# Optimization experiments

Hardware: AMD Instinct MI355X
Metric: run time of the kernel (lower is better)

Reference implementation:

```python
"""Hybrid decoder trunk: parallel gMLP chunked spatial gating and an RG-LRU recurrence, merged by sigmoid gates, followed by a convolutional gated FFN.

Input  x: (BATCH, SEQ, D_MODEL) float32.
Output  : (BATCH, SEQ, D_MODEL) = final RMSNorm of the residual stream after DEPTH layers.
Each layer:
  h = RMSNorm(x)
  [u | v | x_r | y_r | gA | gB] = h @ W_in            (one combined projection)
  A: y_a = gelu(u) * (tril(W_s) @_chunk LN(gelu(v)) + b_s), with 128-position chunks and 8 head groups
  B: y_b = RG-LRU(causal_conv4(x_r)) * gelu(y_r), with 16 block-diagonal heads
  x += (sigmoid(gA) * (y_a @ P_A) + sigmoid(gB) * (y_b @ P_B)) @ W_out
  x += W_down(gelu(c_g) * c_v), where [c_g | c_v] = causal_conv3(RMSNorm(x) @ W_up)
"""
import jax, jax.numpy as jnp
from jax import lax

D_MODEL = 4096
BATCH = 4
SEQ = 2048
DEPTH = 1

SG_WIDTH = 2048
SG_GROUPS = 8
SG_GROUP_DIM = SG_WIDTH // SG_GROUPS
CHUNK = 128
LRU_WIDTH = 4096
LRU_HEADS = 16
LRU_HEAD_DIM = LRU_WIDTH // LRU_HEADS
LRU_CONV = 4
LRU_C = 8.0
FFN_WIDTH = 3 * D_MODEL
FFN_CONV = 3
EPS = 1e-6
IN_SPLITS = [SG_WIDTH, 2 * SG_WIDTH, 2 * SG_WIDTH + LRU_WIDTH, 2 * SG_WIDTH + 2 * LRU_WIDTH,
             2 * SG_WIDTH + 2 * LRU_WIDTH + D_MODEL]
IN_COLS = 2 * SG_WIDTH + 2 * LRU_WIDTH + 2 * D_MODEL


def rmsnorm(x, g):
    xf = x.astype(jnp.float32)
    var = jnp.mean(xf * xf, axis=-1, keepdims=True)
    return (xf * lax.rsqrt(var + EPS) * g.astype(jnp.float32)).astype(x.dtype)


def layernorm(x, g, b):
    xf = x.astype(jnp.float32)
    mu = jnp.mean(xf, axis=-1, keepdims=True)
    xc = xf - mu
    var = jnp.mean(xc * xc, axis=-1, keepdims=True)
    return (xc * lax.rsqrt(var + EPS) * g.astype(jnp.float32) + b.astype(jnp.float32)).astype(x.dtype)


def causal_dwconv(x, w, b):
    K = w.shape[0]
    S = x.shape[1]
    xp = jnp.pad(x, ((0, 0), (K - 1, 0), (0, 0)))
    w = w.astype(x.dtype)
    out = xp[:, 0:S] * w[0]
    for k in range(1, K):
        out = out + xp[:, k:k + S] * w[k]
    return out + b.astype(x.dtype)


def spatial_gating(u, v, ln_g, ln_b, w_s, b_s):
    B, S, _ = u.shape
    vn = layernorm(v, ln_g, ln_b).reshape(B, S // CHUNK, CHUNK, SG_GROUPS, SG_GROUP_DIM)
    mask = jnp.tril(jnp.ones((CHUNK, CHUNK), dtype=bool))
    w = jnp.where(mask, w_s, 0.0).astype(vn.dtype)
    mixed = jnp.einsum('gts,bcsgd->bctgd', w, vn) + b_s.T.astype(vn.dtype)[:, :, None]
    return u * mixed.reshape(B, S, SG_WIDTH)


def rg_lru(x, w_a, b_a, w_x, b_x, lam):
    B, S, W = x.shape
    xf = x.astype(jnp.float32)
    xh = xf.reshape(B, S, LRU_HEADS, LRU_HEAD_DIM)
    rec_gate = jax.nn.sigmoid(jnp.einsum('bshi,hij->bshj', xh, w_a.astype(jnp.float32)).reshape(B, S, W)
                              + b_a.astype(jnp.float32))
    in_gate = jax.nn.sigmoid(jnp.einsum('bshi,hij->bshj', xh, w_x.astype(jnp.float32)).reshape(B, S, W)
                             + b_x.astype(jnp.float32))
    log_a = -LRU_C * rec_gate * jax.nn.softplus(-lam.astype(jnp.float32))
    a = jnp.exp(log_a)
    gated_x = jnp.sqrt(-jnp.expm1(2.0 * log_a)) * (in_gate * xf)

    def combine(left, right):
        a1, b1 = left
        a2, b2 = right
        return a1 * a2, a2 * b1 + b2

    _, h = lax.associative_scan(combine, (a, gated_x), axis=1)
    return h.astype(x.dtype)


def hybrid_layer(x, g_mix, w_in, sg_ln_g, sg_ln_b, sg_w, sg_b, lru_conv_w, lru_conv_b,
                 lru_wa, lru_ba, lru_wx, lru_bx, lru_lam, p_sg, p_lru, w_out,
                 g_ffn, w_up, ffn_conv_w, ffn_conv_b, w_down):
    h = rmsnorm(x, g_mix)
    proj = h @ w_in.astype(h.dtype)
    z_u, z_v, x_r, y_r, gate_a, gate_b = jnp.split(proj, IN_SPLITS, axis=-1)
    y_a = spatial_gating(jax.nn.gelu(z_u), jax.nn.gelu(z_v), sg_ln_g, sg_ln_b, sg_w, sg_b)
    x_r = causal_dwconv(x_r, lru_conv_w, lru_conv_b)
    y_b = rg_lru(x_r, lru_wa, lru_ba, lru_wx, lru_bx, lru_lam) * jax.nn.gelu(y_r)
    merged = (jax.nn.sigmoid(gate_a) * (y_a @ p_sg.astype(y_a.dtype))
              + jax.nn.sigmoid(gate_b) * (y_b @ p_lru.astype(y_b.dtype)))
    x = x + merged @ w_out.astype(merged.dtype)
    h = rmsnorm(x, g_ffn)
    up = causal_dwconv(h @ w_up.astype(h.dtype), ffn_conv_w, ffn_conv_b)
    c_gate, c_val = jnp.split(up, 2, axis=-1)
    x = x + (jax.nn.gelu(c_gate) * c_val) @ w_down.astype(up.dtype)
    return x


def setup_inputs(seed: int = 0) -> dict:
    key = jax.random.key(seed)
    ks = jax.random.split(key, 24)
    f32 = jnp.float32
    L = DEPTH

    def nrm(k, shape, scale):
        return jax.random.normal(k, shape, f32) * scale

    a0 = jax.random.uniform(ks[14], (L, LRU_WIDTH), f32, 0.9, 0.999)
    p = a0 ** (1.0 / LRU_C)
    lru_lam = jnp.log(p) - jnp.log1p(-p)
    return {
        "x": nrm(ks[0], (BATCH, SEQ, D_MODEL), 1.0),
        "g_mix": 1.0 + nrm(ks[1], (L, D_MODEL), 0.02),
        "w_in": nrm(ks[2], (L, D_MODEL, IN_COLS), D_MODEL ** -0.5),
        "sg_ln_g": 1.0 + nrm(ks[3], (L, SG_WIDTH), 0.02),
        "sg_ln_b": nrm(ks[4], (L, SG_WIDTH), 0.02),
        "sg_w": nrm(ks[5], (L, SG_GROUPS, CHUNK, CHUNK), CHUNK ** -0.5),
        "sg_b": 1.0 + nrm(ks[6], (L, SG_GROUPS, CHUNK), 0.02),
        "lru_conv_w": nrm(ks[7], (L, LRU_CONV, LRU_WIDTH), LRU_CONV ** -0.5),
        "lru_conv_b": nrm(ks[8], (L, LRU_WIDTH), 0.02),
        "lru_wa": nrm(ks[9], (L, LRU_HEADS, LRU_HEAD_DIM, LRU_HEAD_DIM), LRU_HEAD_DIM ** -0.5),
        "lru_ba": nrm(ks[10], (L, LRU_WIDTH), 0.02),
        "lru_wx": nrm(ks[11], (L, LRU_HEADS, LRU_HEAD_DIM, LRU_HEAD_DIM), LRU_HEAD_DIM ** -0.5),
        "lru_bx": nrm(ks[12], (L, LRU_WIDTH), 0.02),
        "lru_lam": lru_lam,
        "p_sg": nrm(ks[15], (L, SG_WIDTH, D_MODEL), SG_WIDTH ** -0.5),
        "p_lru": nrm(ks[16], (L, LRU_WIDTH, D_MODEL), LRU_WIDTH ** -0.5),
        "w_out": nrm(ks[17], (L, D_MODEL, D_MODEL), D_MODEL ** -0.5),
        "g_ffn": 1.0 + nrm(ks[18], (L, D_MODEL), 0.02),
        "w_up": nrm(ks[19], (L, D_MODEL, 2 * FFN_WIDTH), D_MODEL ** -0.5),
        "ffn_conv_w": nrm(ks[20], (L, FFN_CONV, 2 * FFN_WIDTH), FFN_CONV ** -0.5),
        "ffn_conv_b": nrm(ks[21], (L, 2 * FFN_WIDTH), 0.02),
        "w_down": nrm(ks[22], (L, FFN_WIDTH, D_MODEL), FFN_WIDTH ** -0.5),
        "g_final": 1.0 + nrm(ks[23], (D_MODEL,), 0.02),
    }


def reference(x, g_mix, w_in, sg_ln_g, sg_ln_b, sg_w, sg_b, lru_conv_w, lru_conv_b,
              lru_wa, lru_ba, lru_wx, lru_bx, lru_lam, p_sg, p_lru, w_out,
              g_ffn, w_up, ffn_conv_w, ffn_conv_b, w_down, g_final):
    for l in range(DEPTH):
        x = hybrid_layer(x, g_mix[l], w_in[l], sg_ln_g[l], sg_ln_b[l], sg_w[l], sg_b[l],
                         lru_conv_w[l], lru_conv_b[l], lru_wa[l], lru_ba[l], lru_wx[l], lru_bx[l],
                         lru_lam[l], p_sg[l], p_lru[l], w_out[l], g_ffn[l], w_up[l],
                         ffn_conv_w[l], ffn_conv_b[l], w_down[l])
    return rmsnorm(x, g_final)
```

## Files before the change

kernel.hip:

```cpp
#include <hip/hip_runtime.h>
#include <cstdio>
#include <cstdint>

#ifndef MK_N_LAUNCHES
#define MK_N_LAUNCHES 1
#endif

namespace pg8 {
#define PG8_LAS __attribute__((address_space(3)))
typedef unsigned short bf16_t;
typedef short bf16x8 __attribute__((ext_vector_type(8)));
typedef float f32x4 __attribute__((ext_vector_type(4)));
typedef unsigned u32x4 __attribute__((ext_vector_type(4)));
typedef unsigned u32x2 __attribute__((ext_vector_type(2)));
constexpr int BM = 256, BK = 64, HALF = 128, HTB = HALF * BK * 2  , STAGE_BYTES = 8 * HTB, NXCD = 8, WGM = 8;

__host__ __device__ __forceinline__ int lds_byte(int r, int c) { const int st = (r >> 4) * 2 + (c >> 5), rr = r & 15, cc = c & 31, ob = rr * 64 + cc * 2; return st * 1024 + (ob ^ (((ob >> 9) & 1) << 5)); }
__host__ __device__ __forceinline__ void stage_rc(int b, int& R, int& C) { const int st = b / 1024, sb = b % 1024, swz = sb ^ (((sb >> 9) & 1) << 5); R = (st >> 1) * 16 + swz / 64; C = (st & 1) * 32 + (swz % 64) / 2; }
__host__ __device__ __forceinline__ int perm32(int rho) { const int n = rho >> 4, i = rho & 15; return 8 * (i >> 2) + 4 * n + (i & 3); }

struct Unit { int pm, pn; };
struct Gemm { const bf16_t* A; const bf16_t* Bt; int M, N, K; };

struct StaticOrder {
    int nM, nN, nwg, G, c;
    __host__ __device__ void init(int M, int N, int G_, int c_) { nM = M / BM; nN = N / BM; nwg = nM * nN; G = G_; c = c_; }
    __host__ __device__ bool next(int i, Unit& u) const {
        const long L = (long)i * G + c; if (L >= nwg) return false;
        int wgid = (int)L; { const int q = nwg / NXCD, r = nwg % NXCD, xcd = wgid % NXCD, off = wgid / NXCD; wgid = (xcd < r ? xcd * (q + 1) : r * (q + 1) + (xcd - r) * q) + off; }
        const int nig = WGM * nN, gid = wgid / nig, fm = gid * WGM, gsz = (nM - fm) < WGM ? (nM - fm) : WGM;
        u.pm = fm + ((wgid % nig) % gsz); u.pn = (wgid % nig) / gsz; return true;
    }
    __device__ __forceinline__ void a_ready(const Unit&) const {}
    __device__ __forceinline__ void done(const Unit&) const {}
};

__device__ __forceinline__ unsigned cvt_pk_bf16(float lo, float hi) { unsigned r; asm volatile("v_cvt_pk_bf16_f32 %0, %1, %2" : "=v"(r) : "v"(lo), "v"(hi)); return r; }
__device__ __forceinline__ float bf_lo(unsigned w) { return __uint_as_float(w << 16); }
__device__ __forceinline__ float bf_hi(unsigned w) { return __uint_as_float(w & 0xffff0000u); }
__device__ __forceinline__ float sigmoid_f(float z) { return __builtin_amdgcn_rcpf(1.0f + __builtin_amdgcn_exp2f(-1.4426950409f * z)); }
__device__ __forceinline__ float gelu_tanh_f(float v) { const float z = 1.5957691216f * (v + 0.044715f * v * v * v); return v * sigmoid_f(z); }


struct EpiProj {
    static constexpr bool PERM = true, AFTER_DRAIN = false, PERMA = false;
    bf16_t *GU, *GV, *XR, *GYR, *SGA, *SGB; float *vsum, *vsq;
    __device__ __forceinline__ void operator()(const f32x4 (&acc)[2][2][4][2], const Unit& u, int wr, int wc, int fr, int fq) const {
        const int pn = u.pn; bf16_t* base; int ldc, colt, act;
        if (pn < 8)       { base = GU;  ldc = 2048; colt = pn * 256;        act = 1; }
        else if (pn < 16) { base = GV;  ldc = 2048; colt = (pn - 8) * 256;  act = 1; }
        else if (pn < 32) { base = XR;  ldc = 4096; colt = (pn - 16) * 256; act = 0; }
        else if (pn < 48) { base = GYR; ldc = 4096; colt = (pn - 32) * 256; act = 1; }
        else if (pn < 64) { base = SGA; ldc = 4096; colt = (pn - 48) * 256; act = 2; }
        else              { base = SGB; ldc = 4096; colt = (pn - 64) * 256; act = 2; }
        const bool st = (pn >= 8) && (pn < 16);
        const int row0 = u.pm * BM + wr * 64 + fr, col0 = colt + wc * 32 + 8 * fq;
#pragma unroll
        for (int ai = 0; ai < 2; ++ai)
#pragma unroll
            for (int m = 0; m < 4; ++m) { const int row = row0 + ai * HALF + m * 16; bf16_t* rowp = base + (size_t)row * ldc + col0; float s = 0.f, q = 0.f;
#pragma unroll
                for (int bj = 0; bj < 2; ++bj) { f32x4 v0 = acc[ai][bj][m][0], v1 = acc[ai][bj][m][1];
                    if (act == 1) {
#pragma unroll
                        for (int j = 0; j < 4; ++j) { v0[j] = gelu_tanh_f(v0[j]); v1[j] = gelu_tanh_f(v1[j]); } }
                    else if (act == 2) {
#pragma unroll
                        for (int j = 0; j < 4; ++j) { v0[j] = sigmoid_f(v0[j]); v1[j] = sigmoid_f(v1[j]); } }
                    if (st) {
#pragma unroll
                        for (int j = 0; j < 4; ++j) { s += v0[j] + v1[j]; q += v0[j] * v0[j] + v1[j] * v1[j]; } }
                    u32x4 w; w.x = cvt_pk_bf16(v0[0], v0[1]); w.y = cvt_pk_bf16(v0[2], v0[3]); w.z = cvt_pk_bf16(v1[0], v1[1]); w.w = cvt_pk_bf16(v1[2], v1[3]);
                    *(u32x4*)(rowp + bj * HALF) = w; }
                if (st) { s += __shfl_xor(s, 16); s += __shfl_xor(s, 32); q += __shfl_xor(q, 16); q += __shfl_xor(q, 32);
// ... 459 lines not shown
        const unsigned old = xb_add(&bar[XB_XSUB(b.x)], 1u);
        const unsigned gen = old / nloc;
        if (old + 1u == (gen + 1u) * nloc) {
            __builtin_amdgcn_fence(__ATOMIC_RELEASE, "agent");
            asm volatile("s_waitcnt vmcnt(0)" ::: "memory");
            const unsigned og = xb_add(&bar[XB_TOP], 1u);
            const unsigned tg = og / nx;
            if (og + 1u == (tg + 1u) * nx) xb_add(&bar[XB_TOPGEN], 1u);
            else XB_SPIN(xb_ld(&bar[XB_TOPGEN]) == tg, bar);
            __builtin_amdgcn_fence(__ATOMIC_ACQUIRE, "agent");
            xb_add(&bar[XB_XGEN(b.x)], 1u);
            asm volatile("s_waitcnt vmcnt(0)" ::: "memory");
        } else {
            XB_SPIN(xb_ld(&bar[XB_XGEN(b.x)]) == gen, bar);
            __builtin_amdgcn_fence(__ATOMIC_ACQUIRE, "agent");
            asm volatile("s_waitcnt vmcnt(0)" ::: "memory");
        }
    }
    __syncthreads();
}

__device__ __forceinline__ int opaque_tid() { int t = threadIdx.x; asm volatile("" : "+v"(t)); return t; }
__device__ __forceinline__ float wave_sum(float v) {
#pragma unroll
    for (int o = 1; o < 64; o <<= 1) v += __shfl_xor(v, o);
    return v;
}
__device__ __forceinline__ void tr_tile(const float* __restrict__ W, int ldw, bf16* __restrict__ WT, int ldt, int k0, int n0, int dn0, const float* __restrict__ gain, LAS unsigned* scr, int lane) {
    const int nl = (lane & 15) * 4, kq = lane >> 4;
    f32x4 v[16];
#pragma unroll
    for (int i = 0; i < 8; ++i)
#pragma unroll
        for (int h = 0; h < 2; ++h) v[2 * i + h] = *(const f32x4*)(W + (size_t)(k0 + 8 * i + 2 * kq + h) * ldw + n0 + nl);
    if (gain) {
#pragma unroll
        for (int i = 0; i < 8; ++i)
#pragma unroll
            for (int h = 0; h < 2; ++h) v[2 * i + h] *= gain[k0 + 8 * i + 2 * kq + h]; }
#pragma unroll
    for (int i = 0; i < 8; ++i)
#pragma unroll
        for (int j = 0; j < 4; ++j) scr[(nl + j) * 33 + 4 * i + kq] = cvt_pk_bf16(v[2 * i][j], v[2 * i + 1][j]);
    LDS_WAIT(); asm volatile("" ::: "memory");
    const int c = lane & 7, nr = lane >> 3;
#pragma unroll
    for (int it = 0; it < 8; ++it) { const int n = 8 * it + nr; const LAS unsigned* s = scr + n * 33 + 4 * c;
        u32x4 o; o.x = s[0]; o.y = s[1]; o.z = s[2]; o.w = s[3];
        *(u32x4*)(WT + (size_t)(dn0 + n) * ldt + k0 + 8 * c) = o; }
    LDS_WAIT(); asm volatile("" ::: "memory");
}

struct Args { const float* in[23]; float* out; unsigned char* ws; int ph_lo, ph_hi; };

__device__ __forceinline__ void p0_prologue(const Args& a, LAS unsigned char* lds, int vcu, int G) {
    const int tid = opaque_tid(), lane = tid & 63, wave = __builtin_amdgcn_readfirstlane(tid >> 6);
    unsigned char* ws = a.ws;
    LAS unsigned* scr = (LAS unsigned*)(lds + wave * 8448);
    const int gw = vcu * NWAVES + wave, NGW = G * NWAVES;
    constexpr int T_IN = (DM / 64) * (INC / 64), T_UP = (DM / 64) * (UPN / 64), T_DN = (FFW / 64) * (DM / 64), T_PA = (SGW / 64) * (DM / 64), T_PB = (LW / 64) * (DM / 64), T_WO = (DM / 64) * (DM / 64), T_G = LH * 16;
    constexpr int NT = T_IN + T_UP + T_DN + T_PA + T_PB + T_WO + 2 * T_G;
    for (int it = gw; it < NT; it += NGW) {
        int r = it;
        if (r < T_IN) { const int nb = INC / 64; tr_tile(a.in[2], INC, (bf16*)(ws + WS_WIN), DM, 64 * (r / nb), 64 * (r % nb), 64 * (r % nb), nullptr, scr, lane); continue; } r -= T_IN;
        if (r < T_UP) { const int nb = UPN / 64; const int n0 = 64 * (r % nb); const int ch = (n0 < FFW) ? n0 : n0 - FFW; const int dn0 = (ch >> 7) * 256 + (ch & 127) + ((n0 < FFW) ? 0 : 128);
          tr_tile(a.in[18], UPN, (bf16*)(ws + WS_WUP), DM, 64 * (r / nb), n0, dn0, a.in[17], scr, lane); continue; } r -= T_UP;
        if (r < T_DN) { const int nb = DM / 64; tr_tile(a.in[21], DM, (bf16*)(ws + WS_WDN), FFW, 64 * (r / nb), 64 * (r % nb), 64 * (r % nb), nullptr, scr, lane); continue; } r -= T_DN;
        if (r < T_PA) { const int nb = DM / 64; tr_tile(a.in[14], DM, (bf16*)(ws + WS_PA), LW  , 64 * (r / nb), 64 * (r % nb), 64 * (r % nb), nullptr, scr, lane); continue; } r -= T_PA;
        if (r < T_PB) { const int nb = DM / 64; tr_tile(a.in[15], DM, (bf16*)(ws + WS_PB), LW, 64 * (r / nb), 64 * (r % nb), 64 * (r % nb), nullptr, scr, lane); continue; } r -= T_PB;
        if (r < T_WO) { const int nb = DM / 64; tr_tile(a.in[16], DM, (bf16*)(ws + WS_WOUT), DM, 64 * (r / nb), 64 * (r % nb), 64 * (r % nb), nullptr, scr, lane); continue; } r -= T_WO;
        if (r < T_G) { const int hd = r >> 4, t = r & 15; tr_tile(a.in[9] + (size_t)hd * LHD * LHD, LHD, (bf16*)(ws + WS_WA) + (size_t)hd * LHD * LHD, LHD, 64 * (t >> 2), 64 * (t & 3), 64 * (t & 3), nullptr, scr, lane); continue; } r -= T_G;
        { const int hd = r >> 4, t = r & 15; tr_tile(a.in[11] + (size_t)hd * LHD * LHD, LHD, (bf16*)(ws + WS_WX) + (size_t)hd * LHD * LHD, LHD, 64 * (t >> 2), 64 * (t & 3), 64 * (t & 3), nullptr, scr, lane); }
    }
    const float* x = a.in[0]; const f32x4* gm = (const f32x4*)a.in[1] + lane; bf16* H = (bf16*)(ws + WS_H);
    for (int m = gw; m < M; m += NGW) {
        const f32x4* xr = (const f32x4*)(x + (size_t)m * DM) + lane; f32x4 v[16]; float s = 0.f;
#pragma unroll
        for (int j = 0; j < 16; ++j) { v[j] = xr[64 * j]; s += (v[j][0] * v[j][0] + v[j][1] * v[j][1]) + (v[j][2] * v[j][2] + v[j][3] * v[j][3]); }
        const float rs = 1.0f / sqrtf(wave_sum(s) * (1.0f / DM) + EPS);
        u32x2* o = (u32x2*)(H + (size_t)m * DM) + lane;
#pragma unroll
        for (int j = 0; j < 16; ++j) { const f32x4 g = gm[64 * j]; u32x2 w; w.x = cvt_pk_bf16(v[j][0] * rs * g[0], v[j][1] * rs * g[1]); w.y = cvt_pk_bf16(v[j][2] * rs * g[2], v[j][3] * rs * g[3]); o[64 * j] = w; }
    }
}

constexpr int MA_PITCH = 272;
constexpr int MA_WT = 0, MA_VN = 128 * MA_PITCH;
__device__ __forceinline__ void mixer_a_unit(const Args& a, LAS unsigned char* lds, int unit) {
    const int tid = opaque_tid(), lane = tid & 63, wave = __builtin_amdgcn_readfirstlane(tid >> 6);
    unsigned char* ws = a.ws;
    const int g = unit & 7, bc = unit >> 3;
    const int R0 = bc * CHUNK, C0 = g * SGD;
    const bf16* GU = (const bf16*)(ws + WS_GU); const bf16* GV = (const bf16*)(ws + WS_GV); bf16* YA = (bf16*)(ws + WS_YA);
    const float* vsum = (const float*)(ws + WS_CTL) + CW_VSUM; const float* vsq = (const float*)(ws + WS_CTL) + CW_VSQ;
    { const int t = tid >> 2, sq = tid & 3; const float* src = a.in[5] + ((size_t)g * CHUNK + t) * CHUNK + 32 * sq;
#pragma unroll
      for (int i = 0; i < 4; ++i) { const f32x4 w0 = *(const f32x4*)(src + 8 * i), w1 = *(const f32x4*)(src + 8 * i + 4); const int s0 = 32 * sq + 8 * i;
          float e[8] = {w0[0], w0[1], w0[2], w0[3], w1[0], w1[1], w1[2], w1[3]};
#pragma unroll
          for (int j = 0; j < 8; ++j) e[j] = (s0 + j <= t) ? e[j] : 0.f;
          u32x4 o; o.x = cvt_pk_bf16(e[0], e[1]); o.y = cvt_pk_bf16(e[2], e[3]); o.z = cvt_pk_bf16(e[4], e[5]); o.w = cvt_pk_bf16(e[6], e[7]);
          *(LAS u32x4*)(lds + MA_WT + t * MA_PITCH + s0 * 2) = o; } }
    { const int s0 = 2 * lane; const int r0 = R0 + s0;
      const float mu0 = vsum[r0] * (1.0f / SGW), mu1 = vsum[r0 + 1] * (1.0f / SGW);
      const float rs0 = 1.0f / sqrtf(fmaxf(vsq[r0] * (1.0f / SGW) - mu0 * mu0, 0.f) + EPS), rs1 = 1.0f / sqrtf(fmaxf(vsq[r0 + 1] * (1.0f / SGW) - mu1 * mu1, 0.f) + EPS);
#pragma unroll
      for (int it = 0; it < 4; ++it) { const int cg = wave * 4 + it; const int col = C0 + 8 * cg;
          const u32x4 q0 = *(const u32x4*)(GV + (size_t)r0 * SGW + col), q1 = *(const u32x4*)(GV + (size_t)(r0 + 1) * SGW + col);
          const f32x4 lg0 = *(const f32x4*)(a.in[3] + col), lg1 = *(const f32x4*)(a.in[3] + col + 4), lb0 = *(const f32x4*)(a.in[4] + col), lb1 = *(const f32x4*)(a.in[4] + col + 4);
          const float x0[8] = {bf_lo(q0.x), bf_hi(q0.x), bf_lo(q0.y), bf_hi(q0.y), bf_lo(q0.z), bf_hi(q0.z), bf_lo(q0.w), bf_hi(q0.w)};
          const float x1[8] = {bf_lo(q1.x), bf_hi(q1.x), bf_lo(q1.y), bf_hi(q1.y), bf_lo(q1.z), bf_hi(q1.z), bf_lo(q1.w), bf_hi(q1.w)};
          const float lg[8] = {lg0[0], lg0[1], lg0[2], lg0[3], lg1[0], lg1[1], lg1[2], lg1[3]}, lb[8] = {lb0[0], lb0[1], lb0[2], lb0[3], lb1[0], lb1[1], lb1[2], lb1[3]};
#pragma unroll
          for (int j = 0; j < 8; ++j) { const float n0 = (x0[j] - mu0) * rs0 * lg[j] + lb[j], n1 = (x1[j] - mu1) * rs1 * lg[j] + lb[j];
              *(LAS unsigned*)(lds + MA_VN + (8 * cg + j) * MA_PITCH + 4 * lane) = cvt_pk_bf16(n0, n1); } } }
    LDS_WAIT(); __syncthreads();
    const int fr = lane & 15, fq = lane >> 4;
    f32x4 acc[8][2];
#pragma unroll
    for (int m = 0; m < 8; ++m) { acc[m][0] = (f32x4){0.f, 0.f, 0.f, 0.f}; acc[m][1] = (f32x4){0.f, 0.f, 0.f, 0.f}; }
#pragma unroll
    for (int ks = 0; ks < 4; ++ks) {
        bf16x8 vf[2];
#pragma unroll
        for (int n = 0; n < 2; ++n) vf[n] = *(const LAS bf16x8*)(lds + MA_VN + (32 * wave + 16 * n + fr) * MA_PITCH + (32 * ks + 8 * fq) * 2);
#pragma unroll
        for (int m = 0; m < 8; ++m) { if (32 * ks > 16 * m + 15) continue;
            const bf16x8 wf = *(const LAS bf16x8*)(lds + MA_WT + (16 * m + fr) * MA_PITCH + (32 * ks + 8 * fq) * 2);
#pragma unroll
            for (int n = 0; n < 2; ++n) acc[m][n] = __builtin_amdgcn_mfma_f32_16x16x32_bf16(vf[n], wf, acc[m][n], 0, 0, 0); }
    }
#pragma unroll
    for (int m = 0; m < 8; ++m) { const int t = 16 * m + fr; const float bs = a.in[6][g * CHUNK + t];
#pragma unroll
        for (int n = 0; n < 2; ++n) { const size_t off = (size_t)(R0 + t) * SGW + C0 + 32 * wave + 16 * n + 4 * fq, offy = (size_t)(R0 + t) * LW + C0 + 32 * wave + 16 * n + 4 * fq; const u32x2 gu = *(const u32x2*)(GU + off);
            u32x2 o; o.x = cvt_pk_bf16(bf_lo(gu.x) * (acc[m][n][0] + bs), bf_hi(gu.x) * (acc[m][n][1] + bs)); o.y = cvt_pk_bf16(bf_lo(gu.y) * (acc[m][n][2] + bs), bf_hi(gu.y) * (acc[m][n][3] + bs));
            *(u32x2*)(YA + offy) = o; } }
    __syncthreads();
}

constexpr int MB_XPITCH = 528;
constexpr int MB_XC = 0, MB_AG = 128 * MB_XPITCH  , MB_CTAB = MB_AG + 128 * 65 * 8  ;
static_assert(MB_CTAB + 5 * 256 * 4 <= MISC_OFF, "mixer B LDS map");
typedef float f32x2 __attribute__((ext_vector_type(2)));
__device__ __forceinline__ void mixer_b_unit(const Args& a, LAS unsigned char* lds, int unit) {
    const int tid = opaque_tid(), lane = tid & 63, wave = __builtin_amdgcn_readfirstlane(tid >> 6);
    unsigned char* ws = a.ws;
    const int q = unit & 3, hd = (unit >> 2) & 15, b = unit >> 6;
    const int HC = hd * LHD, OC = HC + 64 * q;
    const bf16* XR = (const bf16*)(ws + WS_XR); const bf16* GYR = (const bf16*)(ws + WS_GYR); bf16* YB = (bf16*)(ws + WS_YB);
    const bf16* WaT = (const bf16*)(ws + WS_WA) + (size_t)hd * LHD * LHD; const bf16* WxT = (const bf16*)(ws + WS_WX) + (size_t)hd * LHD * LHD;
    const int fr = lane & 15, fq = lane >> 4, cb = wave & 3, rh = wave >> 2;
    bf16x8 bfa[8], bfx[8];
#pragma unroll
    for (int ks = 0; ks < 8; ++ks) { const size_t o = (size_t)(64 * q + 16 * cb + fr) * LHD + 32 * ks + 8 * fq; bfa[ks] = *(const bf16x8*)(WaT + o); bfx[ks] = *(const bf16x8*)(WxT + o); }
    float ba[4], bx[4], sp[4];
#pragma unroll
    for (int e = 0; e < 4; ++e) { const int col = OC + 16 * cb + 4 * fq + e; ba[e] = a.in[10][col]; bx[e] = a.in[12][col]; sp[e] = -8.0f * log1pf(expf(-a.in[13][col])); }
    const int cg = tid & 31, rg = tid >> 5;
    LAS float* ctab = (LAS float*)(lds + MB_CTAB);
    for (int i = tid; i < 5 * LHD; i += NWAVES * 64) { const int k = i >> 8, c = i & 255; ctab[i] = (k < 4) ? a.in[7][(size_t)k * LW + HC + c] : a.in[8][HC + c]; }
    LAS f32x2* ag = (LAS f32x2*)(lds + MB_AG);
    const int c8 = lane & 7, rgp = lane >> 3;
    float carry = 0.f;
    const bf16* xrp = XR + ((size_t)b * SEQ + 8 * rg) * LW + HC + 8 * cg;
    u32x4 raw[11];
#pragma unroll
    for (int i = 0; i < 11; ++i) raw[i] = (8 * rg - 3 + i >= 0) ? *(const u32x4*)(xrp + (ptrdiff_t)(i - 3) * LW) : (u32x4){0u, 0u, 0u, 0u};
    LDS_WAIT(); __syncthreads();
    for (int step = 0; step < SEQ / 128; ++step) {
        const int t0 = step * 128; const size_t rowbase = (size_t)b * SEQ + t0;
        { f32x4 cw[5][2];
#pragma unroll
          for (int k = 0; k < 5; ++k) { cw[k][0] = *(const LAS f32x4*)(ctab + k * LHD + 8 * cg); cw[k][1] = *(const LAS f32x4*)(ctab + k * LHD + 8 * cg + 4); }
#pragma unroll
          for (int r = 0; r < 8; ++r) { float o[8];
#pragma unroll
              for (int j = 0; j < 8; ++j) o[j] = cw[4][j >> 2][j & 3];
#pragma unroll
              for (int k = 0; k < 4; ++k) { const u32x4 w = raw[r + k];
                  o[0] += cw[k][0][0] * bf_lo(w.x); o[1] += cw[k][0][1] * bf_hi(w.x); o[2] += cw[k][0][2] * bf_lo(w.y); o[3] += cw[k][0][3] * bf_hi(w.y);
                  o[4] += cw[k][1][0] * bf_lo(w.z); o[5] += cw[k][1][1] * bf_hi(w.z); o[6] += cw[k][1][2] * bf_lo(w.w); o[7] += cw[k][1][3] * bf_hi(w.w); }
              u32x4 p; p.x = cvt_pk_bf16(o[0], o[1]); p.y = cvt_pk_bf16(o[2], o[3]); p.z = cvt_pk_bf16(o[4], o[5]); p.w = cvt_pk_bf16(o[6], o[7]);
              *(LAS u32x4*)(lds + MB_XC + (8 * rg + r) * MB_XPITCH + 16 * cg) = p; } }
        if (step + 1 < SEQ / 128) {
#pragma unroll
            for (int i = 0; i < 11; ++i) raw[i] = *(const u32x4*)(xrp + (ptrdiff_t)(t0 + 128 + i - 3) * LW); }
        const size_t gb = (rowbase + 16 * rgp) * LW + OC + 8 * wave + c8;
        unsigned short yr[16];
#pragma unroll
        for (int i = 0; i < 16; ++i) yr[i] = GYR[gb + (size_t)i * LW];
        LDS_BARRIER();
        { f32x4 ca[4], cx[4];
#pragma unroll
          for (int m = 0; m < 4; ++m) { ca[m] = (f32x4){0.f, 0.f, 0.f, 0.f}; cx[m] = (f32x4){0.f, 0.f, 0.f, 0.f}; }
#pragma unroll
          for (int ks = 0; ks < 8; ++ks)
#pragma unroll
              for (int m = 0; m < 4; ++m) { const bf16x8 af = *(const LAS bf16x8*)(lds + MB_XC + (64 * rh + 16 * m + fr) * MB_XPITCH + (32 * ks + 8 * fq) * 2);
                  ca[m] = __builtin_amdgcn_mfma_f32_16x16x32_bf16(bfa[ks], af, ca[m], 0, 0, 0); cx[m] = __builtin_amdgcn_mfma_f32_16x16x32_bf16(bfx[ks], af, cx[m], 0, 0, 0); }
#pragma unroll
          for (int m = 0; m < 4; ++m) { const int r = 64 * rh + 16 * m + fr; const int cl = 16 * cb + 4 * fq;
              const u32x2 xw = *(const LAS u32x2*)(lds + MB_XC + r * MB_XPITCH + (64 * q + cl) * 2);
              const float xv[4] = {bf_lo(xw.x), bf_hi(xw.x), bf_lo(xw.y), bf_hi(xw.y)};
#pragma unroll
              for (int e = 0; e < 4; ++e) { const float rgt = sigmoid_f(ca[m][e] + ba[e]), ig = sigmoid_f(cx[m][e] + bx[e]);
                  const float la = rgt * sp[e]; const float av = __builtin_amdgcn_exp2f(1.4426950409f * la);
                  const float y = 2.0f * la;
                  const float om = (y > -0.0625f) ? -y * (1.0f + y * (0.5f + y * (0.16666667f + y * 0.041666668f))) : (1.0f - av * av);
                  ag[r * 65 + cl + e] = (f32x2){av, __builtin_amdgcn_sqrtf(om) * ig * xv[e]}; } } }
        LDS_BARRIER();
        { f32x2 v[16]; float P = 1.f, Hh = 0.f;
#pragma unroll
          for (int i = 0; i < 16; ++i) { v[i] = ag[(16 * rgp + i) * 65 + 8 * wave + c8]; Hh = v[i].x * Hh + v[i].y; P *= v[i].x; }
#pragma unroll
          for (int d = 8; d < 64; d <<= 1) { const float Pp = __shfl_up(P, d), Hp = __shfl_up(Hh, d); if (lane >= d) { Hh = P * Hp + Hh; P = P * Pp; } }
          const float Pe = __shfl_up(P, 8), He = __shfl_up(Hh, 8);
          float c = (rgp == 0) ? carry : (Pe * carry + He);
          const float Pt = __shfl(P, 56 + c8), Ht = __shfl(Hh, 56 + c8);
          carry = Pt * carry + Ht;
#pragma unroll
          for (int i = 0; i < 16; ++i) { c = v[i].x * c + v[i].y; const float y = c * __uint_as_float((unsigned)yr[i] << 16); YB[gb + (size_t)i * LW] = (bf16)(cvt_pk_bf16(y, 0.f) & 0xffffu); } }
    }
    __syncthreads();
}

__device__ __forceinline__ void p6_fixup(const Args& a, int vcu, int G) {
    const int gt = vcu * (NWAVES * 64) + opaque_tid(), NT = G * NWAVES * 64;
    unsigned char* ws = a.ws; const float* HEAD = (const float*)(ws + WS_HEAD); const float* TAIL = (const float*)(ws + WS_TAIL); bf16* Gb = (bf16*)(ws + WS_G);
    const float* cw = a.in[19]; const float* cbv = a.in[20];
    for (int item = gt; item < 32 * 96 * 128; item += NT) {
        const int jj = item & 127, t = item >> 7, pn = t % 96, pm = t / 96; const int c = 128 * pn + jj;
        const float* hb = HEAD + ((size_t)(pm * 96 + pn) * 2) * 256;
        const float h0g = hb[jj], h1g = hb[256 + jj], h0v = hb[128 + jj], h1v = hb[256 + 128 + jj];
        float t0g = 0.f, t1g = 0.f, t0v = 0.f, t1v = 0.f;
        if (pm & 7) { const float* tb = TAIL + ((size_t)((pm - 1) * 96 + pn) * 2) * 256; t0g = tb[jj]; t1g = tb[256 + jj]; t0v = tb[128 + jj]; t1v = tb[256 + 128 + jj]; }
        const float wg0 = cw[c], wg1 = cw[UPN + c], wg2 = cw[2 * UPN + c], wv0 = cw[FFW + c], wv1 = cw[UPN + FFW + c], wv2 = cw[2 * UPN + FFW + c], bg = cbv[c], bv = cbv[FFW + c];
        const float g0 = bg + wg0 * t0g + wg1 * t1g + wg2 * h0g, v0 = bv + wv0 * t0v + wv1 * t1v + wv2 * h0v;
        const float g1 = bg + wg0 * t1g + wg1 * h0g + wg2 * h1g, v1 = bv + wv0 * t1v + wv1 * h0v + wv2 * h1v;
        Gb[(size_t)(256 * pm) * FFW + c] = (bf16)(cvt_pk_bf16(gelu_tanh_f(g0) * v0, 0.f) & 0xffffu);
        Gb[(size_t)(256 * pm + 1) * FFW + c] = (bf16)(cvt_pk_bf16(gelu_tanh_f(g1) * v1, 0.f) & 0xffffu);
    }
}

__device__ __forceinline__ void p8_final(const Args& a, int vcu, int G) {
    const int tid = opaque_tid(), lane = tid & 63, gw = vcu * NWAVES + __builtin_amdgcn_readfirstlane(tid >> 6), NGW = G * NWAVES;
    const float* rss = (const float*)(a.ws + WS_CTL) + CW_RSS3; const f32x4* gf = (const f32x4*)a.in[22] + lane;
    for (int m = gw; m < M; m += NGW) { const float rs = 1.0f / sqrtf(rss[m] * (1.0f / DM) + EPS); f32x4* o = (f32x4*)(a.out + (size_t)m * DM) + lane;
#pragma unroll
        for (int j = 0; j < 16; ++j) { const f32x4 v = o[64 * j], g = gf[64 * j]; o[64 * j] = v * rs * g; } }
}

__global__ void __launch_bounds__(NWAVES * 64, 2) hyb_fwd(Args args) {
    extern __shared__ __attribute__((aligned(16))) unsigned char lds_raw[];
    LAS unsigned char* lds = (LAS unsigned char*)lds_raw;
// ... 100 lines not shown
```

Before: 4.132 ms.

## Overlap weight transpose-conversion with RG-LRU recurrence steps and shrink scan tile

Moves conversion of W_up, P_B and W_out from the serial prologue into the RG-LRU mixer loop. Each wave issues loads for two 32x32 conversion tiles per step and finishes them after the scan, so latency-bound recurrence work hides the conversion traffic. The mixer step is halved to 64 rows. The W_x fragment now comes from LDS instead of registers, and spatial-gating global loads are hoisted earlier. Also adds nontemporal loads, a shuffle-broadcast gain, and a folded GELU constant, at the cost of more LDS use and tighter coupling between phases.

```diff
diff --git a/kernel.hip b/kernel.hip
--- a/kernel.hip
+++ b/kernel.hip
@@ -39,7 +39,7 @@
 __device__ __forceinline__ float bf_lo(unsigned w) { return __uint_as_float(w << 16); }
 __device__ __forceinline__ float bf_hi(unsigned w) { return __uint_as_float(w & 0xffff0000u); }
 __device__ __forceinline__ float sigmoid_f(float z) { return __builtin_amdgcn_rcpf(1.0f + __builtin_amdgcn_exp2f(-1.4426950409f * z)); }
-__device__ __forceinline__ float gelu_tanh_f(float v) { const float z = 1.5957691216f * (v + 0.044715f * v * v * v); return v * sigmoid_f(z); }
+__device__ __forceinline__ float gelu_tanh_f(float v) { const float t = v * (-2.3022082f + -0.10294324f * v * v); return v * __builtin_amdgcn_rcpf(1.0f + __builtin_amdgcn_exp2f(t)); }
 
 
 struct EpiProj {
@@ -565,12 +565,13 @@
 #pragma unroll
     for (int i = 0; i < 8; ++i)
 #pragma unroll
-        for (int h = 0; h < 2; ++h) v[2 * i + h] = *(const f32x4*)(W + (size_t)(k0 + 8 * i + 2 * kq + h) * ldw + n0 + nl);
+        for (int h = 0; h < 2; ++h) v[2 * i + h] = __builtin_nontemporal_load((const f32x4*)(W + (size_t)(k0 + 8 * i + 2 * kq + h) * ldw + n0 + nl));
     if (gain) {
+        const float gl = gain[k0 + lane];
 #pragma unroll
         for (int i = 0; i < 8; ++i)
 #pragma unroll
-            for (int h = 0; h < 2; ++h) v[2 * i + h] *= gain[k0 + 8 * i + 2 * kq + h]; }
+            for (int h = 0; h < 2; ++h) v[2 * i + h] *= __shfl(gl, 8 * i + 2 * kq + h); }
 #pragma unroll
     for (int i = 0; i < 8; ++i)
 #pragma unroll
@@ -585,23 +586,58 @@
 }
 
 struct Args { const float* in[23]; float* out; unsigned char* ws; int ph_lo, ph_hi; };
+
+constexpr int CV_UP = (DM / 32) * (UPN / 32), CV_DN = (FFW / 32) * (DM / 32), CV_PA = (SGW / 32) * (DM / 32), CV_PB = (LW / 32) * (DM / 32), CV_WO = (DM / 32) * (DM / 32);
+constexpr int CV_TILES = CV_UP + CV_PB + CV_WO;
+constexpr int MBT = 64, MB_STEPS = SEQ / MBT, CV_SLOTS = 2;
+static_assert(CV_TILES <= NB * LH * 4 * MB_STEPS * NWAVES * CV_SLOTS, "every tile has a slot");
+struct CvtTile { const float* src; bf16* dst; const float* gain; int ldw, ldt, valid, has_gain; };
+__device__ __forceinline__ CvtTile cvt_decode(const Args& a, int t) {
+    CvtTile c; c.src = a.in[18]; c.dst = nullptr; c.gain = a.in[17]; c.ldw = 0; c.ldt = 0; c.valid = 0; c.has_gain = 0;
+    if (t < CV_UP) { const int kb = t % (DM / 32), nb = t / (DM / 32); const int n0 = 32 * nb; const int ch = (n0 < FFW) ? n0 : n0 - FFW; const int dn0 = (ch >> 7) * 256 + (ch & 127) + ((n0 < FFW) ? 0 : 128);
+        c.src = a.in[18] + (size_t)(32 * kb) * UPN + n0; c.dst = (bf16*)(a.ws + WS_WUP) + (size_t)dn0 * DM + 32 * kb; c.gain = a.in[17] + 32 * kb; c.ldw = UPN; c.ldt = DM; c.valid = 1; c.has_gain = 1; return c; }
+    const float* W; bf16* WT; int KB, N, K;
+    if ((t -= CV_UP) < CV_PB) { W = a.in[15]; WT = (bf16*)(a.ws + WS_PB); KB = LW / 32; N = DM; K = LW; }
+    else if ((t -= CV_PB) < CV_WO) { W = a.in[16]; WT = (bf16*)(a.ws + WS_WOUT); KB = DM / 32; N = DM; K = DM; }
+    else return c;
+    const int kb = t % KB, nb = t / KB;
+    c.src = W + (size_t)(32 * kb) * N + 32 * nb; c.dst = WT + (size_t)(32 * nb) * K + 32 * kb; c.ldw = N; c.ldt = K; c.valid = 1; return c;
+}
+__device__ __forceinline__ void cvt_issue(const CvtTile& c, f32x4 (&v)[4], float& gl, int lane) {
+    const float* p = c.src + (size_t)(2 * (lane >> 3)) * c.ldw + 4 * (lane & 7);
+#pragma unroll
+    for (int i = 0; i < 2; ++i)
+#pragma unroll
+        for (int h = 0; h < 2; ++h) v[2 * i + h] = __builtin_nontemporal_load((const f32x4*)(p + (size_t)(16 * i + h) * c.ldw));
+    gl = c.gain[lane & 31];
+}
+__device__ __forceinline__ void cvt_finish(const CvtTile& c, const f32x4 (&v)[4], float gl, LAS unsigned* scr, int lane) {
+    if (c.valid) { const int n4 = 4 * (lane & 7), kq = lane >> 3; gl = c.has_gain ? gl : 1.0f;
+#pragma unroll
+        for (int i = 0; i < 2; ++i) { const float g0 = __shfl(gl, 2 * kq + 16 * i), g1 = __shfl(gl, 2 * kq + 16 * i + 1);
+#pragma unroll
+            for (int j = 0; j < 4; ++j) scr[(n4 + j) * 17 + kq + 8 * i] = cvt_pk_bf16(v[2 * i][j] * g0, v[2 * i + 1][j] * g1); }
+        LDS_WAIT(); asm volatile("" ::: "memory");
+        const int cc = lane & 3, nr = lane >> 2;
+#pragma unroll
+        for (int it = 0; it < 2; ++it) { const int n = nr + 16 * it; const LAS unsigned* sp_ = scr + n * 17 + 4 * cc;
+            u32x4 o; o.x = sp_[0]; o.y = sp_[1]; o.z = sp_[2]; o.w = sp_[3];
+            *(u32x4*)(c.dst + (size_t)n * c.ldt + 8 * cc) = o; }
+        LDS_WAIT(); asm volatile("" ::: "memory"); }
+}
 
 __device__ __forceinline__ void p0_prologue(const Args& a, LAS unsigned char* lds, int vcu, int G) {
     const int tid = opaque_tid(), lane = tid & 63, wave = __builtin_amdgcn_readfirstlane(tid >> 6);
     unsigned char* ws = a.ws;
     LAS unsigned* scr = (LAS unsigned*)(lds + wave * 8448);
     const int gw = vcu * NWAVES + wave, NGW = G * NWAVES;
-    constexpr int T_IN = (DM / 64) * (INC / 64), T_UP = (DM / 64) * (UPN / 64), T_DN = (FFW / 64) * (DM / 64), T_PA = (SGW / 64) * (DM / 64), T_PB = (LW / 64) * (DM / 64), T_WO = (DM / 64) * (DM / 64), T_G = LH * 16;
-    constexpr int NT = T_IN + T_UP + T_DN + T_PA + T_PB + T_WO + 2 * T_G;
+    constexpr int T_IN = (DM / 64) * (INC / 64), T_DN = (FFW / 64) * (DM / 64), T_PA = (SGW / 64) * (DM / 64), T_G = LH * 16;
+    constexpr int NT = T_IN + T_DN + T_PA + 2 * T_G;
     for (int it = gw; it < NT; it += NGW) {
         int r = it;
         if (r < T_IN) { const int nb = INC / 64; tr_tile(a.in[2], INC, (bf16*)(ws + WS_WIN), DM, 64 * (r / nb), 64 * (r % nb), 64 * (r % nb), nullptr, scr, lane); continue; } r -= T_IN;
-        if (r < T_UP) { const int nb = UPN / 64; const int n0 = 64 * (r % nb); const int ch = (n0 < FFW) ? n0 : n0 - FFW; const int dn0 = (ch >> 7) * 256 + (ch & 127) + ((n0 < FFW) ? 0 : 128);
-          tr_tile(a.in[18], UPN, (bf16*)(ws + WS_WUP), DM, 64 * (r / nb), n0, dn0, a.in[17], scr, lane); continue; } r -= T_UP;
         if (r < T_DN) { const int nb = DM / 64; tr_tile(a.in[21], DM, (bf16*)(ws + WS_WDN), FFW, 64 * (r / nb), 64 * (r % nb), 64 * (r % nb), nullptr, scr, lane); continue; } r -= T_DN;
         if (r < T_PA) { const int nb = DM / 64; tr_tile(a.in[14], DM, (bf16*)(ws + WS_PA), LW  , 64 * (r / nb), 64 * (r % nb), 64 * (r % nb), nullptr, scr, lane); continue; } r -= T_PA;
-        if (r < T_PB) { const int nb = DM / 64; tr_tile(a.in[15], DM, (bf16*)(ws + WS_PB), LW, 64 * (r / nb), 64 * (r % nb), 64 * (r % nb), nullptr, scr, lane); continue; } r -= T_PB;
-        if (r < T_WO) { const int nb = DM / 64; tr_tile(a.in[16], DM, (bf16*)(ws + WS_WOUT), DM, 64 * (r / nb), 64 * (r % nb), 64 * (r % nb), nullptr, scr, lane); continue; } r -= T_WO;
         if (r < T_G) { const int hd = r >> 4, t = r & 15; tr_tile(a.in[9] + (size_t)hd * LHD * LHD, LHD, (bf16*)(ws + WS_WA) + (size_t)hd * LHD * LHD, LHD, 64 * (t >> 2), 64 * (t & 3), 64 * (t & 3), nullptr, scr, lane); continue; } r -= T_G;
         { const int hd = r >> 4, t = r & 15; tr_tile(a.in[11] + (size_t)hd * LHD * LHD, LHD, (bf16*)(ws + WS_WX) + (size_t)hd * LHD * LHD, LHD, 64 * (t >> 2), 64 * (t & 3), 64 * (t & 3), nullptr, scr, lane); }
     }
@@ -626,20 +662,27 @@
     const int R0 = bc * CHUNK, C0 = g * SGD;
     const bf16* GU = (const bf16*)(ws + WS_GU); const bf16* GV = (const bf16*)(ws + WS_GV); bf16* YA = (bf16*)(ws + WS_YA);
     const float* vsum = (const float*)(ws + WS_CTL) + CW_VSUM; const float* vsq = (const float*)(ws + WS_CTL) + CW_VSQ;
-    { const int t = tid >> 2, sq = tid & 3; const float* src = a.in[5] + ((size_t)g * CHUNK + t) * CHUNK + 32 * sq;
-#pragma unroll
-      for (int i = 0; i < 4; ++i) { const f32x4 w0 = *(const f32x4*)(src + 8 * i), w1 = *(const f32x4*)(src + 8 * i + 4); const int s0 = 32 * sq + 8 * i;
-          float e[8] = {w0[0], w0[1], w0[2], w0[3], w1[0], w1[1], w1[2], w1[3]};
-#pragma unroll
-          for (int j = 0; j < 8; ++j) e[j] = (s0 + j <= t) ? e[j] : 0.f;
-          u32x4 o; o.x = cvt_pk_bf16(e[0], e[1]); o.y = cvt_pk_bf16(e[2], e[3]); o.z = cvt_pk_bf16(e[4], e[5]); o.w = cvt_pk_bf16(e[6], e[7]);
-          *(LAS u32x4*)(lds + MA_WT + t * MA_PITCH + s0 * 2) = o; } }
-    { const int s0 = 2 * lane; const int r0 = R0 + s0;
-      const float mu0 = vsum[r0] * (1.0f / SGW), mu1 = vsum[r0 + 1] * (1.0f / SGW);
-      const float rs0 = 1.0f / sqrtf(fmaxf(vsq[r0] * (1.0f / SGW) - mu0 * mu0, 0.f) + EPS), rs1 = 1.0f / sqrtf(fmaxf(vsq[r0 + 1] * (1.0f / SGW) - mu1 * mu1, 0.f) + EPS);
+    const int t_ = tid >> 2, sq = tid & 3; const float* src = a.in[5] + ((size_t)g * CHUNK + t_) * CHUNK + 32 * sq;
+    f32x4 wraw[8];
+#pragma unroll
+    for (int i = 0; i < 8; ++i) wraw[i] = *(const f32x4*)(src + 4 * i);
+    const int s0l = 2 * lane; const int r0 = R0 + s0l;
+    const float vs0 = vsum[r0], vs1 = vsum[r0 + 1], vq0 = vsq[r0], vq1 = vsq[r0 + 1];
+    u32x4 gq[4][2];
+#pragma unroll
+    for (int it = 0; it < 4; ++it) { const int col = C0 + 8 * (wave * 4 + it); gq[it][0] = *(const u32x4*)(GV + (size_t)r0 * SGW + col); gq[it][1] = *(const u32x4*)(GV + (size_t)(r0 + 1) * SGW + col); }
+#pragma unroll
+    for (int i = 0; i < 4; ++i) { const f32x4 w0 = wraw[2 * i], w1 = wraw[2 * i + 1]; const int s0 = 32 * sq + 8 * i;
+        float e[8] = {w0[0], w0[1], w0[2], w0[3], w1[0], w1[1], w1[2], w1[3]};
+#pragma unroll
+        for (int j = 0; j < 8; ++j) e[j] = (s0 + j <= t_) ? e[j] : 0.f;
+        u32x4 o; o.x = cvt_pk_bf16(e[0], e[1]); o.y = cvt_pk_bf16(e[2], e[3]); o.z = cvt_pk_bf16(e[4], e[5]); o.w = cvt_pk_bf16(e[6], e[7]);
+        *(LAS u32x4*)(lds + MA_WT + t_ * MA_PITCH + s0 * 2) = o; }
+    { const float mu0 = vs0 * (1.0f / SGW), mu1 = vs1 * (1.0f / SGW);
+      const float rs0 = 1.0f / sqrtf(fmaxf(vq0 * (1.0f / SGW) - mu0 * mu0, 0.f) + EPS), rs1 = 1.0f / sqrtf(fmaxf(vq1 * (1.0f / SGW) - mu1 * mu1, 0.f) + EPS);
 #pragma unroll
       for (int it = 0; it < 4; ++it) { const int cg = wave * 4 + it; const int col = C0 + 8 * cg;
-          const u32x4 q0 = *(const u32x4*)(GV + (size_t)r0 * SGW + col), q1 = *(const u32x4*)(GV + (size_t)(r0 + 1) * SGW + col);
+          const u32x4 q0 = gq[it][0], q1 = gq[it][1];
           const f32x4 lg0 = *(const f32x4*)(a.in[3] + col), lg1 = *(const f32x4*)(a.in[3] + col + 4), lb0 = *(const f32x4*)(a.in[4] + col), lb1 = *(const f32x4*)(a.in[4] + col + 4);
           const float x0[8] = {bf_lo(q0.x), bf_hi(q0.x), bf_lo(q0.y), bf_hi(q0.y), bf_lo(q0.z), bf_hi(q0.z), bf_lo(q0.w), bf_hi(q0.w)};
           const float x1[8] = {bf_lo(q1.x), bf_hi(q1.x), bf_lo(q1.y), bf_hi(q1.y), bf_lo(q1.z), bf_hi(q1.z), bf_lo(q1.w), bf_hi(q1.w)};
@@ -652,6 +695,11 @@
     f32x4 acc[8][2];
 #pragma unroll
     for (int m = 0; m < 8; ++m) { acc[m][0] = (f32x4){0.f, 0.f, 0.f, 0.f}; acc[m][1] = (f32x4){0.f, 0.f, 0.f, 0.f}; }
+    u32x2 guv[8][2]; float bsv[8];
+#pragma unroll
+    for (int m = 0; m < 8; ++m) { bsv[m] = a.in[6][g * CHUNK + 16 * m + fr];
+#pragma unroll
+        for (int n = 0; n < 2; ++n) guv[m][n] = *(const u32x2*)(GU + (size_t)(R0 + 16 * m + fr) * SGW + C0 + 32 * wave + 16 * n + 4 * fq); }
 #pragma unroll
     for (int ks = 0; ks < 4; ++ks) {
         bf16x8 vf[2];
@@ -664,17 +712,17 @@
             for (int n = 0; n < 2; ++n) acc[m][n] = __builtin_amdgcn_mfma_f32_16x16x32_bf16(vf[n], wf, acc[m][n], 0, 0, 0); }
     }
 #pragma unroll
-    for (int m = 0; m < 8; ++m) { const int t = 16 * m + fr; const float bs = a.in[6][g * CHUNK + t];
-#pragma unroll
-        for (int n = 0; n < 2; ++n) { const size_t off = (size_t)(R0 + t) * SGW + C0 + 32 * wave + 16 * n + 4 * fq, offy = (size_t)(R0 + t) * LW + C0 + 32 * wave + 16 * n + 4 * fq; const u32x2 gu = *(const u32x2*)(GU + off);
+    for (int m = 0; m < 8; ++m) { const int t = 16 * m + fr; const float bs = bsv[m];
+#pragma unroll
+        for (int n = 0; n < 2; ++n) { const size_t offy = (size_t)(R0 + t) * LW + C0 + 32 * wave + 16 * n + 4 * fq; const u32x2 gu = guv[m][n];
             u32x2 o; o.x = cvt_pk_bf16(bf_lo(gu.x) * (acc[m][n][0] + bs), bf_hi(gu.x) * (acc[m][n][1] + bs)); o.y = cvt_pk_bf16(bf_lo(gu.y) * (acc[m][n][2] + bs), bf_hi(gu.y) * (acc[m][n][3] + bs));
             *(u32x2*)(YA + offy) = o; } }
     __syncthreads();
 }
 
 constexpr int MB_XPITCH = 528;
-constexpr int MB_XC = 0, MB_AG = 128 * MB_XPITCH  , MB_CTAB = MB_AG + 128 * 65 * 8  ;
-static_assert(MB_CTAB + 5 * 256 * 4 <= MISC_OFF, "mixer B LDS map");
+constexpr int MB_XC = 0, MB_AG = MBT * MB_XPITCH  , MB_CTAB = MB_AG + MBT * 65 * 8  , MB_CVT = MB_CTAB + 5 * 256 * 4  , MB_WX = MB_CVT + NWAVES * 32 * 17 * 4  ;
+static_assert(MB_WX + 64 * MB_XPITCH <= MISC_OFF, "mixer B LDS map");
 typedef float f32x2 __attribute__((ext_vector_type(2)));
 __device__ __forceinline__ void mixer_b_unit(const Args& a, LAS unsigned char* lds, int unit) {
     const int tid = opaque_tid(), lane = tid & 63, wave = __builtin_amdgcn_readfirstlane(tid >> 6);
@@ -684,9 +732,12 @@
     const bf16* XR = (const bf16*)(ws + WS_XR); const bf16* GYR = (const bf16*)(ws + WS_GYR); bf16* YB = (bf16*)(ws + WS_YB);
     const bf16* WaT = (const bf16*)(ws + WS_WA) + (size_t)hd * LHD * LHD; const bf16* WxT = (const bf16*)(ws + WS_WX) + (size_t)hd * LHD * LHD;
     const int fr = lane & 15, fq = lane >> 4, cb = wave & 3, rh = wave >> 2;
-    bf16x8 bfa[8], bfx[8];
-#pragma unroll
-    for (int ks = 0; ks < 8; ++ks) { const size_t o = (size_t)(64 * q + 16 * cb + fr) * LHD + 32 * ks + 8 * fq; bfa[ks] = *(const bf16x8*)(WaT + o); bfx[ks] = *(const bf16x8*)(WxT + o); }
+    bf16x8 bfa[8];
+#pragma unroll
+    for (int ks = 0; ks < 8; ++ks) { const size_t o = (size_t)(64 * q + 16 * cb + fr) * LHD + 32 * ks + 8 * fq; bfa[ks] = *(const bf16x8*)(WaT + o); }
+    { const int wrw = tid >> 3, wch = tid & 7;
+#pragma unroll
+      for (int i = 0; i < 4; ++i) *(LAS u32x4*)(lds + MB_WX + wrw * MB_XPITCH + (wch * 4 + i) * 16) = *(const u32x4*)(WxT + (size_t)(64 * q + wrw) * LHD + (wch * 4 + i) * 8); }
     float ba[4], bx[4], sp[4];
 #pragma unroll
     for (int e = 0; e < 4; ++e) { const int col = OC + 16 * cb + 4 * fq + e; ba[e] = a.in[10][col]; bx[e] = a.in[12][col]; sp[e] = -8.0f * log1pf(expf(-a.in[13][col])); }
@@ -694,20 +745,23 @@
     LAS float* ctab = (LAS float*)(lds + MB_CTAB);
     for (int i = tid; i < 5 * LHD; i += NWAVES * 64) { const int k = i >> 8, c = i & 255; ctab[i] = (k < 4) ? a.in[7][(size_t)k * LW + HC + c] : a.in[8][HC + c]; }
     LAS f32x2* ag = (LAS f32x2*)(lds + MB_AG);
+    LAS unsigned* cscr = (LAS unsigned*)(lds + MB_CVT + wave * (32 * 17 * 4));
     const int c8 = lane & 7, rgp = lane >> 3;
     float carry = 0.f;
-    const bf16* xrp = XR + ((size_t)b * SEQ + 8 * rg) * LW + HC + 8 * cg;
-    u32x4 raw[11];
-#pragma unroll
-    for (int i = 0; i < 11; ++i) raw[i] = (8 * rg - 3 + i >= 0) ? *(const u32x4*)(xrp + (ptrdiff_t)(i - 3) * LW) : (u32x4){0u, 0u, 0u, 0u};
+    const bf16* xrp = XR + ((size_t)b * SEQ + 4 * rg) * LW + HC + 8 * cg;
+    u32x4 raw[7];
+#pragma unroll
+    for (int i = 0; i < 7; ++i) raw[i] = (4 * rg - 3 + i >= 0) ? *(const u32x4*)(xrp + (ptrdiff_t)(i - 3) * LW) : (u32x4){0u, 0u, 0u, 0u};
+    const int sidu = (unit * MB_STEPS * NWAVES + wave) * CV_SLOTS;
     LDS_WAIT(); __syncthreads();
-    for (int step = 0; step < SEQ / 128; ++step) {
-        const int t0 = step * 128; const size_t rowbase = (size_t)b * SEQ + t0;
+    for (int step = 0; step < MB_STEPS; ++step) {
+        const int t0 = step * MBT; const size_t rowbase = (size_t)b * SEQ + t0;
+        const bool more = step + 1 < MB_STEPS;
         { f32x4 cw[5][2];
 #pragma unroll
           for (int k = 0; k < 5; ++k) { cw[k][0] = *(const LAS f32x4*)(ctab + k * LHD + 8 * cg); cw[k][1] = *(const LAS f32x4*)(ctab + k * LHD + 8 * cg + 4); }
 #pragma unroll
-          for (int r = 0; r < 8; ++r) { float o[8];
+          for (int r = 0; r < 4; ++r) { float o[8];
 #pragma unroll
               for (int j = 0; j < 8; ++j) o[j] = cw[4][j >> 2][j & 3];
 #pragma unroll
@@ -715,25 +769,30 @@
                   o[0] += cw[k][0][0] * bf_lo(w.x); o[1] += cw[k][0][1] * bf_hi(w.x); o[2] += cw[k][0][2] * bf_lo(w.y); o[3] += cw[k][0][3] * bf_hi(w.y);
                   o[4] += cw[k][1][0] * bf_lo(w.z); o[5] += cw[k][1][1] * bf_hi(w.z); o[6] += cw[k][1][2] * bf_lo(w.w); o[7] += cw[k][1][3] * bf_hi(w.w); }
               u32x4 p; p.x = cvt_pk_bf16(o[0], o[1]); p.y = cvt_pk_bf16(o[2], o[3]); p.z = cvt_pk_bf16(o[4], o[5]); p.w = cvt_pk_bf16(o[6], o[7]);
-              *(LAS u32x4*)(lds + MB_XC + (8 * rg + r) * MB_XPITCH + 16 * cg) = p; } }
-        if (step + 1 < SEQ / 128) {
-#pragma unroll
-            for (int i = 0; i < 11; ++i) raw[i] = *(const u32x4*)(xrp + (ptrdiff_t)(t0 + 128 + i - 3) * LW); }
-        const size_t gb = (rowbase + 16 * rgp) * LW + OC + 8 * wave + c8;
-        unsigned short yr[16];
-#pragma unroll
-        for (int i = 0; i < 16; ++i) yr[i] = GYR[gb + (size_t)i * LW];
+              *(LAS u32x4*)(lds + MB_XC + (4 * rg + r) * MB_XPITCH + 16 * cg) = p; } }
+        const size_t gb = (rowbase + 8 * rgp) * LW + OC + 8 * wave + c8;
+        unsigned short yr[8];
+#pragma unroll
+        for (int i = 0; i < 8; ++i) yr[i] = GYR[gb + (size_t)i * LW];
+        { const int tn = more ? t0 + MBT : t0;
+#pragma unroll
+          for (int i = 0; i < 7; ++i) raw[i] = *(const u32x4*)(xrp + (ptrdiff_t)(tn + i - 3) * LW); }
+        f32x4 cvA[4], cvB[4]; float glA, glB;
+        const int sid = sidu + step * NWAVES * CV_SLOTS;
+        const CvtTile ctA = cvt_decode(a, sid), ctB = cvt_decode(a, sid + 1);
+        cvt_issue(ctA, cvA, glA, lane); cvt_issue(ctB, cvB, glB, lane);
         LDS_BARRIER();
-        { f32x4 ca[4], cx[4];
-#pragma unroll
-          for (int m = 0; m < 4; ++m) { ca[m] = (f32x4){0.f, 0.f, 0.f, 0.f}; cx[m] = (f32x4){0.f, 0.f, 0.f, 0.f}; }
+        { f32x4 ca[2], cx[2];
+#pragma unroll
+          for (int m = 0; m < 2; ++m) { ca[m] = (f32x4){0.f, 0.f, 0.f, 0.f}; cx[m] = (f32x4){0.f, 0.f, 0.f, 0.f}; }
 #pragma unroll
           for (int ks = 0; ks < 8; ++ks)
 #pragma unroll
-              for (int m = 0; m < 4; ++m) { const bf16x8 af = *(const LAS bf16x8*)(lds + MB_XC + (64 * rh + 16 * m + fr) * MB_XPITCH + (32 * ks + 8 * fq) * 2);
-                  ca[m] = __builtin_amdgcn_mfma_f32_16x16x32_bf16(bfa[ks], af, ca[m], 0, 0, 0); cx[m] = __builtin_amdgcn_mfma_f32_16x16x32_bf16(bfx[ks], af, cx[m], 0, 0, 0); }
-#pragma unroll
-          for (int m = 0; m < 4; ++m) { const int r = 64 * rh + 16 * m + fr; const int cl = 16 * cb + 4 * fq;
+              for (int m = 0; m < 2; ++m) { const bf16x8 af = *(const LAS bf16x8*)(lds + MB_XC + (32 * rh + 16 * m + fr) * MB_XPITCH + (32 * ks + 8 * fq) * 2);
+                  const bf16x8 bxf = *(const LAS bf16x8*)(lds + MB_WX + (16 * cb + fr) * MB_XPITCH + (32 * ks + 8 * fq) * 2);
+                  ca[m] = __builtin_amdgcn_mfma_f32_16x16x32_bf16(bfa[ks], af, ca[m], 0, 0, 0); cx[m] = __builtin_amdgcn_mfma_f32_16x16x32_bf16(bxf, af, cx[m], 0, 0, 0); }
+#pragma unroll
+          for (int m = 0; m < 2; ++m) { const int r = 32 * rh + 16 * m + fr; const int cl = 16 * cb + 4 * fq;
               const u32x2 xw = *(const LAS u32x2*)(lds + MB_XC + r * MB_XPITCH + (64 * q + cl) * 2);
               const float xv[4] = {bf_lo(xw.x), bf_hi(xw.x), bf_lo(xw.y), bf_hi(xw.y)};
 #pragma unroll
@@ -743,9 +802,9 @@
                   const float om = (y > -0.0625f) ? -y * (1.0f + y * (0.5f + y * (0.16666667f + y * 0.041666668f))) : (1.0f - av * av);
                   ag[r * 65 + cl + e] = (f32x2){av, __builtin_amdgcn_sqrtf(om) * ig * xv[e]}; } } }
         LDS_BARRIER();
-        { f32x2 v[16]; float P = 1.f, Hh = 0.f;
-#pragma unroll
-          for (int i = 0; i < 16; ++i) { v[i] = ag[(16 * rgp + i) * 65 + 8 * wave + c8]; Hh = v[i].x * Hh + v[i].y; P *= v[i].x; }
+        { f32x2 v[8]; float P = 1.f, Hh = 0.f;
+#pragma unroll
+          for (int i = 0; i < 8; ++i) { v[i] = ag[(8 * rgp + i) * 65 + 8 * wave + c8]; Hh = v[i].x * Hh + v[i].y; P *= v[i].x; }
 #pragma unroll
           for (int d = 8; d < 64; d <<= 1) { const float Pp = __shfl_up(P, d), Hp = __shfl_up(Hh, d); if (lane >= d) { Hh = P * Hp + Hh; P = P * Pp; } }
           const float Pe = __shfl_up(P, 8), He = __shfl_up(Hh, 8);
@@ -753,7 +812,8 @@
           const float Pt = __shfl(P, 56 + c8), Ht = __shfl(Hh, 56 + c8);
           carry = Pt * carry + Ht;
 #pragma unroll
-          for (int i = 0; i < 16; ++i) { c = v[i].x * c + v[i].y; const float y = c * __uint_as_float((unsigned)yr[i] << 16); YB[gb + (size_t)i * LW] = (bf16)(cvt_pk_bf16(y, 0.f) & 0xffffu); } }
+          for (int i = 0; i < 8; ++i) { c = v[i].x * c + v[i].y; const float y = c * __uint_as_float((unsigned)yr[i] << 16); YB[gb + (size_t)i * LW] = (bf16)(cvt_pk_bf16(y, 0.f) & 0xffffu); } }
+        cvt_finish(ctA, cvA, glA, cscr, lane); cvt_finish(ctB, cvB, glB, cscr, lane);
     }
     __syncthreads();
 }
```

Result: no change. 4.103 ms, median of 2 (-0.7%).
